# Kernel optimization log

Hardware: AMD Instinct MI355X
Metric: run time of the kernel (lower is better)

The kernel has to match this reference:

```python
"""Hybrid streaming-encoder block (Hymba-style parallel head groups).

Per layer:
  h = h + 1/2 * SwiGLU(RMSNorm(h))                      (macaron half-step FFN #1)
  u = RMSNorm(h) @ W_in                                  (one combined projection, columns split among head groups)
  a = DSA sparse attention (indexer top-k, gathered keys, partial rotary, chunk-causal)
  r = RWKV-7 time mixing (data-dependent decay, generalized delta-rule vector state)
  h = h + concat([a, r]) @ W_out                        (one output projection)
  h = h + 1/2 * SwiGLU(RMSNorm(h))                      (macaron half-step FFN #2)
final RMSNorm.

Input x: (BATCH, SEQ, D_MODEL) float32.  Output: (BATCH, SEQ, D_MODEL).
"""
import jax, jax.numpy as jnp
from jax import lax
import numpy as np

D_MODEL = 2048
BATCH = 1
SEQ = 16384
DEPTH = 1

CHUNK = 64
Q_BLOCK = 128
ROPE_THETA = 500000.0
ROPE_FRACTION = 4
NORM_EPS = 1e-6

ATTN_HEAD_DIM = 128
ATTN_WIDTH = D_MODEL // 2
ATTN_HEADS = ATTN_WIDTH // ATTN_HEAD_DIM
ATTN_KV_HEADS = max(1, ATTN_HEADS // 4)
KV_WIDTH = ATTN_KV_HEADS * ATTN_HEAD_DIM
IDX_HEADS = 8
IDX_HEAD_DIM = 64
TOPK_MAX = 256

RWKV_HEAD_DIM = 64
RWKV_WIDTH = D_MODEL - ATTN_WIDTH
RWKV_HEADS = RWKV_WIDTH // RWKV_HEAD_DIM
DECAY_LORA = 64
ICLR_LORA = 64
GATE_LORA = 64
GN_EPS = 64e-5

MIX_WIDTH = ATTN_WIDTH + RWKV_WIDTH
D_FF = 5632

PROJ_SPLITS = (ATTN_WIDTH, KV_WIDTH, KV_WIDTH,
               IDX_HEADS * IDX_HEAD_DIM, IDX_HEAD_DIM, IDX_HEADS,
               RWKV_WIDTH, RWKV_WIDTH, RWKV_WIDTH,
               DECAY_LORA, ICLR_LORA, GATE_LORA)
PROJ_WIDTH = sum(PROJ_SPLITS)


def rms_norm(x, g):
    x32 = x.astype(jnp.float32)
    y = x32 * lax.rsqrt(jnp.mean(x32 * x32, axis=-1, keepdims=True) + NORM_EPS)
    return (y * g.astype(jnp.float32)).astype(x.dtype)


def swiglu(x, w_gate, w_up, w_down):
    return (jax.nn.silu(x @ w_gate) * (x @ w_up)) @ w_down


def rope_partial(x, pos):
    dh = x.shape[-1]
    rot = dh // ROPE_FRACTION
    half = rot // 2
    inv_freq = ROPE_THETA ** (-(jnp.arange(half, dtype=jnp.float32) * 2.0 / rot))
    ang = pos.astype(jnp.float32)[:, None] * inv_freq[None, :]
    cos = jnp.cos(ang)[None, :, None, :]
    sin = jnp.sin(ang)[None, :, None, :]
    x32 = x.astype(jnp.float32)
    x1, x2, rest = x32[..., :half], x32[..., half:rot], x32[..., rot:]
    out = jnp.concatenate([x1 * cos - x2 * sin, x2 * cos + x1 * sin, rest], axis=-1)
    return out.astype(x.dtype)


def split_columns(u):
    idx = [int(v) for v in np.cumsum(PROJ_SPLITS)[:-1]]
    return jnp.split(u, idx, axis=-1)


def dsa_attention(q, k, v, qi, ki, wi):
    '''q: [B,S,H,Dh] (roped), k/v: [B,S,G,Dh] (k roped), qi: [B,S,HI,DI], ki: [B,S,DI], wi: [B,S,HI].
    Indexer I[t,s] = sum_h w[t,h] relu(qi[t,h].ki[s]); each query keeps the top-k chunk-causally
    admissible keys and attends over the gathered keys only. Returns [B,S,ATTN_WIDTH].'''
    B, S = q.shape[0], q.shape[1]
    G, R, Dh = ATTN_KV_HEADS, ATTN_HEADS // ATTN_KV_HEADS, ATTN_HEAD_DIM
    k_sel = min(TOPK_MAX, S // 4)
    nblk = S // Q_BLOCK
    key_chunk = jnp.arange(S) // CHUNK
    idx_scale = (IDX_HEADS ** -0.5) * (IDX_HEAD_DIM ** -0.5)
    att_scale = Dh ** -0.5
    ki32 = ki.astype(jnp.float32)

    def to_blocks(a):
        return jnp.moveaxis(a.reshape((B, nblk, Q_BLOCK) + a.shape[2:]), 1, 0)

    qb = to_blocks(q.reshape(B, S, G, R, Dh))
    qib = to_blocks(qi)
    wib = to_blocks(wi)
    tb = jnp.arange(S).reshape(nblk, Q_BLOCK)

    def block(args):
        q_blk, qi_blk, wi_blk, t_blk = args
        s_idx = jnp.einsum('bqhd,bsd->bqhs', qi_blk.astype(jnp.float32), ki32)
        score = jnp.einsum('bqh,bqhs->bqs', wi_blk.astype(jnp.float32) * idx_scale,
                           jax.nn.relu(s_idx))
        q_chunk = t_blk // CHUNK
        admissible = key_chunk[None, :] <= q_chunk[:, None]
        score = jnp.where(admissible[None], score, -jnp.inf)
        _, sel = lax.top_k(score, k_sel)
        valid = (sel // CHUNK) <= q_chunk[None, :, None]
        k_g = jax.vmap(lambda kb, ib: kb[ib])(k, sel)
        v_g = jax.vmap(lambda vb, ib: vb[ib])(v, sel)
        s = jnp.einsum('bqgrd,bqngd->bqgrn', q_blk.astype(jnp.float32),
                       k_g.astype(jnp.float32)) * att_scale
        s = jnp.where(valid[:, :, None, None, :], s, -jnp.inf)
        p = jax.nn.softmax(s, axis=-1)
        o = jnp.einsum('bqgrn,bqngd->bqgrd', p, v_g.astype(jnp.float32))
        return o.astype(q.dtype)

    out = lax.map(block, (qb, qib, wib, tb))
    return jnp.moveaxis(out, 0, 1).reshape(B, S, ATTN_WIDTH)


def token_shift_lerp(p, mu):
    prev = jnp.pad(p, ((0, 0), (1, 0), (0, 0)))[:, :-1]
    return p + (prev - p) * mu


def rwkv7_time_mix(r_p, k_p, v_p, wd_p, ad_p, gd_p, mu_r, mu_k, mu_v, mu_w, mu_a, mu_g,
                   w0, w2, a0, a2, g2, k_k, k_a, r_k, gn_gain, gn_bias):
    '''RWKV-7 time mixing on the RWKV head group. Inputs [B,S,*]; returns [B,S,RWKV_WIDTH].'''
    B, S = r_p.shape[0], r_p.shape[1]
    H, N = RWKV_HEADS, RWKV_HEAD_DIM
    dt = r_p.dtype
    r = token_shift_lerp(r_p, mu_r)
    k = token_shift_lerp(k_p, mu_k)
    v = token_shift_lerp(v_p, mu_v)
    xw = token_shift_lerp(wd_p, mu_w)
    xa = token_shift_lerp(ad_p, mu_a)
    xg = token_shift_lerp(gd_p, mu_g)

    w = -jax.nn.softplus(-(w0 + jnp.tanh(xw) @ w2)) - 0.5
    decay = jnp.exp(-jnp.exp(w.astype(jnp.float32)))
    a = jax.nn.sigmoid((a0 + xa @ a2).astype(jnp.float32))
    g = jax.nn.sigmoid(xg) @ g2

    hd = lambda t: t.reshape(B, S, H, N).astype(jnp.float32)
    r, k, v, a, decay = hd(r), hd(k), hd(v), hd(a), hd(decay)
    kk = k * k_k.reshape(H, N).astype(jnp.float32)
    kk = kk / jnp.maximum(jnp.sqrt(jnp.sum(kk * kk, axis=-1, keepdims=True)), 1e-12)
    k = k * (1.0 + (a - 1.0) * k_a.reshape(H, N).astype(jnp.float32))

    def step(state, xs):
        r_t, w_t, k_t, v_t, a_t, b_t = xs
        sa = jnp.einsum('bhvk,bhk->bhv', state, a_t)
        state = (state * w_t[:, :, None, :] + sa[..., None] * b_t[:, :, None, :]
                 + v_t[..., None] * k_t[:, :, None, :])
        y_t = jnp.einsum('bhvk,bhk->bhv', state, r_t)
        return state, y_t

    tf = lambda t: jnp.moveaxis(t, 1, 0)
    state0 = jnp.zeros((B, H, N, N), jnp.float32)
    _, y = lax.scan(step, state0, (tf(r), tf(decay), tf(k), tf(v), tf(-kk), tf(kk * a)))
    y = jnp.moveaxis(y, 0, 1)

    mean = jnp.mean(y, axis=-1, keepdims=True)
    var = jnp.mean(jnp.square(y - mean), axis=-1, keepdims=True)
    y = ((y - mean) * lax.rsqrt(var + GN_EPS)).reshape(B, S, RWKV_WIDTH)
    y = y * gn_gain.astype(jnp.float32) + gn_bias.astype(jnp.float32)
    bonus = jnp.sum(r * k * r_k.astype(jnp.float32), axis=-1, keepdims=True) * v
    y = y + bonus.reshape(B, S, RWKV_WIDTH)
    return (y * g.astype(jnp.float32)).astype(dt)


def setup_inputs(seed: int = 0) -> dict:
    key = jax.random.key(seed)
    ks = iter(jax.random.split(key, 40))
    L, D, F = DEPTH, D_MODEL, D_FF
    nrm = lambda shape, scale: jax.random.normal(next(ks), shape, jnp.float32) * scale
    gain = lambda shape: 1.0 + nrm(shape, 0.02)
    unif = lambda shape, lo, hi: jax.random.uniform(next(ks), shape, jnp.float32, lo, hi)
    return {
        'x': nrm((BATCH, SEQ, D), 1.0),
        'ffn1_norm': gain((L, D)),
        'ffn1_w_gate': nrm((L, D, F), D ** -0.5),
        'ffn1_w_up': nrm((L, D, F), D ** -0.5),
        'ffn1_w_down': nrm((L, F, D), F ** -0.5),
        'mix_norm': gain((L, D)),
        'w_in': nrm((L, D, PROJ_WIDTH), D ** -0.5),
        'w_out': nrm((L, MIX_WIDTH, D), MIX_WIDTH ** -0.5),
        'rwkv_mu_r': unif((L, RWKV_WIDTH), 0.0, 1.0),
        'rwkv_mu_k': unif((L, RWKV_WIDTH), 0.0, 1.0),
        'rwkv_mu_v': unif((L, RWKV_WIDTH), 0.0, 1.0),
        'rwkv_mu_w': unif((L, DECAY_LORA), 0.0, 1.0),
        'rwkv_mu_a': unif((L, ICLR_LORA), 0.0, 1.0),
        'rwkv_mu_g': unif((L, GATE_LORA), 0.0, 1.0),
        'rwkv_w0': unif((L, RWKV_WIDTH), -6.5, -1.5),
        'rwkv_w2': nrm((L, DECAY_LORA, RWKV_WIDTH), 0.1 * DECAY_LORA ** -0.5),
        'rwkv_a0': nrm((L, RWKV_WIDTH), 0.1),
        'rwkv_a2': nrm((L, ICLR_LORA, RWKV_WIDTH), 0.1 * ICLR_LORA ** -0.5),
        'rwkv_g2': nrm((L, GATE_LORA, RWKV_WIDTH), GATE_LORA ** -0.5),
        'rwkv_k_k': 0.85 + nrm((L, RWKV_WIDTH), 0.02),
        'rwkv_k_a': gain((L, RWKV_WIDTH)),
        'rwkv_r_k': nrm((L, RWKV_HEADS, RWKV_HEAD_DIM), 0.1),
        'rwkv_gn_gain': gain((L, RWKV_WIDTH)),
        'rwkv_gn_bias': nrm((L, RWKV_WIDTH), 0.02),
        'ffn2_norm': gain((L, D)),
        'ffn2_w_gate': nrm((L, D, F), D ** -0.5),
        'ffn2_w_up': nrm((L, D, F), D ** -0.5),
        'ffn2_w_down': nrm((L, F, D), F ** -0.5),
        'final_norm': gain((D,)),
    }


def reference(x, ffn1_norm, ffn1_w_gate, ffn1_w_up, ffn1_w_down, mix_norm, w_in, w_out,
              rwkv_mu_r, rwkv_mu_k, rwkv_mu_v, rwkv_mu_w, rwkv_mu_a, rwkv_mu_g,
              rwkv_w0, rwkv_w2, rwkv_a0, rwkv_a2, rwkv_g2, rwkv_k_k, rwkv_k_a, rwkv_r_k,
              rwkv_gn_gain, rwkv_gn_bias, ffn2_norm, ffn2_w_gate, ffn2_w_up, ffn2_w_down,
              final_norm):
    B, S, _ = x.shape
    pos = jnp.arange(S)
    h = x
    for l in range(DEPTH):
        h = h + 0.5 * swiglu(rms_norm(h, ffn1_norm[l]), ffn1_w_gate[l], ffn1_w_up[l], ffn1_w_down[l])

        u = rms_norm(h, mix_norm[l]) @ w_in[l]
        q, k, v, qi, ki, wi, rr, rk, rv, wd, ad, gd = split_columns(u)

        q = rope_partial(q.reshape(B, S, ATTN_HEADS, ATTN_HEAD_DIM), pos)
        k = rope_partial(k.reshape(B, S, ATTN_KV_HEADS, ATTN_HEAD_DIM), pos)
        v = v.reshape(B, S, ATTN_KV_HEADS, ATTN_HEAD_DIM)
        qi = rope_partial(qi.reshape(B, S, IDX_HEADS, IDX_HEAD_DIM), pos)
        ki = rope_partial(ki.reshape(B, S, 1, IDX_HEAD_DIM), pos)[:, :, 0]
        attn_out = dsa_attention(q, k, v, qi, ki, wi)

        rwkv_out = rwkv7_time_mix(rr, rk, rv, wd, ad, gd,
                                  rwkv_mu_r[l], rwkv_mu_k[l], rwkv_mu_v[l],
                                  rwkv_mu_w[l], rwkv_mu_a[l], rwkv_mu_g[l],
                                  rwkv_w0[l], rwkv_w2[l], rwkv_a0[l], rwkv_a2[l], rwkv_g2[l],
                                  rwkv_k_k[l], rwkv_k_a[l], rwkv_r_k[l],
                                  rwkv_gn_gain[l], rwkv_gn_bias[l])

        h = h + jnp.concatenate([attn_out, rwkv_out], axis=-1) @ w_out[l]

        h = h + 0.5 * swiglu(rms_norm(h, ffn2_norm[l]), ffn2_w_gate[l], ffn2_w_up[l], ffn2_w_down[l])
    return rms_norm(h, final_norm)
```

## Files before the change

### kernel.hip

```cpp
#include <hip/hip_runtime.h>
#include <hip/hip_cooperative_groups.h>
#include <cstdio>
#include <cstdint>
#include <cmath>
namespace cg = cooperative_groups;

#define LAS __attribute__((address_space(3)))
typedef unsigned short bf16_t;
typedef short bf16x8 __attribute__((ext_vector_type(8)));
typedef float f32x4 __attribute__((ext_vector_type(4)));
typedef float f32x2 __attribute__((ext_vector_type(2)));
typedef float f32x16 __attribute__((ext_vector_type(16)));
typedef unsigned u32x4 __attribute__((ext_vector_type(4)));
typedef unsigned u32x2 __attribute__((ext_vector_type(2)));

constexpr int S = 16384, DM = 2048, FF = 5632, PW = 5384, PWP = 5632;
constexpr int NTHR = 512, NWAVES = 8;
constexpr int URR = 0, URK = 1024, URV = 2048, UWD = 3072, UAD = 3136, UGD = 3200, NG1 = 3328, UQ = 3328, UK = 4352, UV = 4608, UQI = 4864, UKI = 5376, UWI = 5440, NG2 = 2304;
static_assert(NG1 + NG2 == 5632, "in-proj column groups");
constexpr float NORM_EPS = 1e-6f, GN_EPS = 64e-5f;
constexpr size_t MiB = 1u << 20;
constexpr size_t WS_U = 0;
constexpr size_t WS_XN = 176 * MiB;
constexpr size_t WS_WB = 240 * MiB;
// ... 23 lines not shown
}

template <int CTRL, int ROWMASK> __device__ __forceinline__ float dppf_m(float oldv, float v) {
    return __builtin_bit_cast(float, __builtin_amdgcn_update_dpp(__builtin_bit_cast(int, oldv), __builtin_bit_cast(int, v), CTRL, ROWMASK, 0xF, false));
}
__device__ __forceinline__ float wave_sum(float v) {
    v += dppf<0xB1>(v); v += dppf<0x4E>(v); v += dppf<0x141>(v); v += dppf<0x140>(v);
    v += dppf_m<0x142, 0xA>(0.f, v);
    v += dppf_m<0x143, 0xC>(0.f, v);
    return __builtin_bit_cast(float, __builtin_amdgcn_readlane(__builtin_bit_cast(int, v), 63));
}
__device__ __forceinline__ float wave_max(float v) {
    v = fmaxf(v, dppf<0xB1>(v)); v = fmaxf(v, dppf<0x4E>(v)); v = fmaxf(v, dppf<0x141>(v)); v = fmaxf(v, dppf<0x140>(v));
    v = fmaxf(v, dppf_m<0x142, 0xA>(v, v));
    v = fmaxf(v, dppf_m<0x143, 0xC>(v, v));
    return __builtin_bit_cast(float, __builtin_amdgcn_readlane(__builtin_bit_cast(int, v), 63));
}
namespace pg8 {
constexpr int BM = 256, BK = 64, HALF = 128, HTB = HALF * BK * 2, STAGE_BYTES = 8 * HTB, NXCD = 8, WGM = 4;
__host__ __device__ __forceinline__ int lds_byte(int r, int c) { const int st = (r >> 4) * 2 + (c >> 5), rr = r & 15, cc = c & 31, ob = rr * 64 + cc * 2; return st * 1024 + (ob ^ (((ob >> 9) & 1) << 5)); }
__host__ __device__ __forceinline__ void stage_rc(int b, int& R, int& C) { const int st = b / 1024, sb = b % 1024, swz = sb ^ (((sb >> 9) & 1) << 5); R = (st >> 1) * 16 + swz / 64; C = (st & 1) * 32 + (swz % 64) / 2; }
__host__ __device__ __forceinline__ int perm32(int rho) { const int n = rho >> 4, i = rho & 15; return 8 * (i >> 2) + 4 * n + (i & 3); }
struct Unit { int pm, pn; };
struct Gemm { const bf16_t* A; const bf16_t* Bt; int M, N, K; };
struct StaticOrder {
    int nM, nN, nwg, G, c;
    __host__ __device__ void init(int M, int N, int G_, int c_) { nM = M / BM; nN = N / BM; nwg = nM * nN; G = G_; c = c_; }
    __host__ __device__ bool next(int i, Unit& u) const {
        const long L = (long)i * G + c; if (L >= nwg) return false;
        int wgid = (int)L; { const int q = nwg / NXCD, r = nwg % NXCD, xcd = wgid % NXCD, off = wgid / NXCD; wgid = (xcd < r ? xcd * (q + 1) : r * (q + 1) + (xcd - r) * q) + off; }
        const int nig = WGM * nN, gid = wgid / nig, fm = gid * WGM, gsz = (nM - fm) < WGM ? (nM - fm) : WGM;
        u.pm = fm + ((wgid % nig) % gsz); u.pn = (wgid % nig) / gsz; return true;
    }
};
__device__ __forceinline__ unsigned cvt_pk_bf16(float lo, float hi) { unsigned r; asm volatile("v_cvt_pk_bf16_f32 %0, %1, %2" : "=v"(r) : "v"(lo), "v"(hi)); return r; }

struct EpiBf16 {
    bf16_t* O; int ldc;
    __device__ __forceinline__ void operator()(const f32x4 (&acc)[2][2][4][2], const Unit& u, int wr, int wc, int fr, int fq) const {
        const int row0 = u.pm * BM + wr * 64 + fr, col0 = u.pn * BM + wc * 32 + 8 * fq;
#pragma unroll
        for (int ai = 0; ai < 2; ++ai)
#pragma unroll
            for (int m = 0; m < 4; ++m) { bf16_t* rowp = O + (size_t)(row0 + ai * HALF + m * 16) * ldc + col0;
#pragma unroll
                for (int bj = 0; bj < 2; ++bj) { const f32x4 v0 = acc[ai][bj][m][0], v1 = acc[ai][bj][m][1];
                    u32x4 w; w.x = cvt_pk_bf16(v0[0], v0[1]); w.y = cvt_pk_bf16(v0[2], v0[3]); w.z = cvt_pk_bf16(v1[0], v1[1]); w.w = cvt_pk_bf16(v1[2], v1[3]);
                    *(u32x4*)(rowp + bj * HALF) = w; } }
    }
};
struct EpiSwiglu {
    bf16_t* O; int ldc;
    __device__ __forceinline__ void operator()(const f32x4 (&acc)[2][2][4][2], const Unit& u, int wr, int wc, int fr, int fq) const {
        const int row0 = u.pm * BM + wr * 64 + fr, col0 = (u.pn * BM + wc * 32) / 2 + 4 * fq;
#pragma unroll
        for (int ai = 0; ai < 2; ++ai)
#pragma unroll
            for (int m = 0; m < 4; ++m) { bf16_t* rowp = O + (size_t)(row0 + ai * HALF + m * 16) * ldc + col0;
#pragma unroll
                for (int bj = 0; bj < 2; ++bj) { const f32x4 g = acc[ai][bj][m][0], up = acc[ai][bj][m][1];
                    float a[4];
#pragma unroll
                    for (int e = 0; e < 4; ++e) a[e] = g[e] * __builtin_amdgcn_rcpf(1.f + __expf(-g[e])) * up[e];
                    u32x2 w; w.x = cvt_pk_bf16(a[0], a[1]); w.y = cvt_pk_bf16(a[2], a[3]);
                    *(u32x2*)(rowp + bj * (HALF / 2)) = w; } }
    }
};
struct EpiResF32 {
    const float* base; float* out; int ldc; float scale;
    __device__ __forceinline__ void operator()(const f32x4 (&acc)[2][2][4][2], const Unit& u, int wr, int wc, int fr, int fq) const {
        const int row0 = u.pm * BM + wr * 64 + fr, col0 = u.pn * BM + wc * 32 + 8 * fq;
#pragma unroll
        for (int ai = 0; ai < 2; ++ai)
#pragma unroll
            for (int m = 0; m < 4; ++m) { const size_t ro = (size_t)(row0 + ai * HALF + m * 16) * ldc + col0;
#pragma unroll
                for (int bj = 0; bj < 2; ++bj) {
                    const f32x4 b0 = *(const f32x4*)(base + ro + bj * HALF), b1 = *(const f32x4*)(base + ro + bj * HALF + 4);
                    *(f32x4*)(out + ro + bj * HALF) = b0 + acc[ai][bj][m][0] * scale;
                    *(f32x4*)(out + ro + bj * HALF + 4) = b1 + acc[ai][bj][m][1] * scale; } }
    }
};

#ifndef PG8_SP2
#define PG8_SP2 false
#endif
template <class Epi, class Sched, bool SP2 = PG8_SP2>
__device__ __forceinline__ void gemm_phase(LAS unsigned char* lds, const Gemm g, const Sched& S, const Epi& E) {
    const int tid = threadIdx.x, wid = __builtin_amdgcn_readfirstlane(tid >> 6), lane = tid & 63, wr = wid >> 2, wc = wid & 3, fr = lane & 15, fq = lane >> 4;
    const int K = g.K, nt = K / BK;
    unsigned voffA[2], voffB[2];
#pragma unroll
    for (int i = 0; i < 2; ++i) { int R, C; stage_rc(tid * 16 + i * 8192, R, C); const int Rb = (R & ~31) + perm32(R & 31);
        voffA[i] = (unsigned)(R * K + C) * 2u; voffB[i] = (unsigned)(Rb * K + C) * 2u; }
    const size_t kstep = (size_t)(BK * 2);
    const size_t hstep = (size_t)HALF * K * 2;
    const size_t tstep = 2 * hstep;
    const unsigned ldsw = (unsigned)wid * 1024u;
    const int aoff = lds_byte(wr * 64 + fr, fq * 8), boff = lds_byte(wc * 32 + fr, fq * 8);
#define PG8_SA(b, h) (((b) * 2 + (h)) * HTB)
#define PG8_SB(b, h) ((4 + (b) * 2 + (h)) * HTB)
#define PG8_STAGE(bufoff, gbase, voff) do { _Pragma("unroll") for (int _i = 0; _i < 2; ++_i) \
        __builtin_amdgcn_global_load_lds((const unsigned*)((const char*)(gbase) + (voff)[_i]), (LAS unsigned*)(lds + (bufoff) + ldsw + _i * 8192), 16, 0, 0); } while (0)
#define PG8_LDA(dst, b, h) do { _Pragma("unroll") for (int m = 0; m < 4; ++m) _Pragma("unroll") for (int k = 0; k < 2; ++k) dst[m][k] = *(const LAS bf16x8*)(lds + PG8_SA(b, h) + aoff + m * 2048 + k * 1024); } while (0)
#define PG8_LDB(dst, b, h) do { _Pragma("unroll") for (int n = 0; n < 2; ++n) _Pragma("unroll") for (int k = 0; k < 2; ++k) dst[n][k] = *(const LAS bf16x8*)(lds + PG8_SB(b, h) + boff + n * 2048 + k * 1024); } while (0)
#define PG8_MMA(ai, bj, At, Bt) do { __builtin_amdgcn_s_setprio(1); _Pragma("unroll") for (int m = 0; m < 4; ++m) _Pragma("unroll") for (int n = 0; n < 2; ++n) _Pragma("unroll") for (int k = 0; k < 2; ++k) \
        acc[ai][bj][m][n] = __builtin_amdgcn_mfma_f32_16x16x32_bf16(Bt[n][k], At[m][k], acc[ai][bj][m][n], 0, 0, 0); __builtin_amdgcn_s_setprio(0); } while (0)
#define PG8_WAIT_V(n) asm volatile("s_waitcnt vmcnt(" #n ")" ::: "memory")
#define PG8_WAIT_L(n) asm volatile("s_waitcnt lgkmcnt(" #n ")" ::: "memory")
#define PG8_BAR __builtin_amdgcn_s_barrier()
#define PG8_SCHED __builtin_amdgcn_sched_barrier(0)
    Unit cur, nxt; int ui = 0;
    if (!S.next(0, cur)) return;
    f32x4 acc[2][2][4][2];
#pragma unroll
    for (int a = 0; a < 2; ++a)
#pragma unroll
        for (int b = 0; b < 2; ++b)
#pragma unroll
            for (int m = 0; m < 4; ++m)
#pragma unroll
                for (int n = 0; n < 2; ++n) acc[a][b][m][n] = (f32x4){0.f, 0.f, 0.f, 0.f};
    bf16x8 At[4][2], B0[2][2], B1[2][2];
    const char* cA = (const char*)g.A + (size_t)cur.pm * tstep; const char* cB = (const char*)g.Bt + (size_t)cur.pn * tstep;
    if constexpr (SP2) {
    PG8_STAGE(PG8_SB(0, 0), cB, voffB); PG8_STAGE(PG8_SB(0, 1), cB + hstep, voffB); PG8_STAGE(PG8_SA(0, 0), cA, voffA); PG8_STAGE(PG8_SA(0, 1), cA + hstep, voffA);
    if (wr == 1) PG8_BAR;
    PG8_WAIT_V(2); PG8_BAR;
    PG8_STAGE(PG8_SB(1, 0), cB + kstep, voffB); PG8_STAGE(PG8_SA(1, 0), cA + kstep, voffA); PG8_STAGE(PG8_SB(1, 1), cB + hstep + kstep, voffB);
    PG8_WAIT_V(6); PG8_BAR;
    } else {
    PG8_STAGE(PG8_SB(0, 0), cB, voffB); PG8_STAGE(PG8_SA(0, 0), cA, voffA); PG8_STAGE(PG8_SB(0, 1), cB + hstep, voffB); PG8_STAGE(PG8_SA(0, 1), cA + hstep, voffA);
    if (wr == 1) PG8_BAR;
    PG8_WAIT_V(4); PG8_BAR;
    PG8_STAGE(PG8_SB(1, 0), cB + kstep, voffB); PG8_STAGE(PG8_SA(1, 0), cA + kstep, voffA); PG8_STAGE(PG8_SB(1, 1), cB + hstep + kstep, voffB);
    PG8_WAIT_V(6); PG8_BAR;
    }
    for (;;) {
        const bool has_next = S.next(ui + 1, nxt);
        const char* nA = has_next ? (const char*)g.A + (size_t)nxt.pm * tstep : cA; const char* nB = has_next ? (const char*)g.Bt + (size_t)nxt.pn * tstep : cB;
        for (int t = 0; t < nt; t += 2) {
            const bool last = (t == nt - 2);
            const char* a1 = cA + (size_t)(t + 1) * kstep;
            const char* a2 = last ? nA : cA + (size_t)(t + 2) * kstep; const char* b2 = last ? nB : cB + (size_t)(t + 2) * kstep;
            const char* a3 = a2 + kstep; const char* b3 = b2 + kstep;
            if constexpr (SP2) {
            PG8_LDB(B0, 0, 0); PG8_LDB(B1, 0, 1); PG8_SCHED; PG8_LDA(At, 0, 0); PG8_STAGE(PG8_SA(1, 1), a1 + hstep, voffA);
            PG8_WAIT_V(8); PG8_WAIT_L(0); PG8_BAR; PG8_MMA(0, 0, At, B0); PG8_MMA(0, 1, At, B1); PG8_BAR; PG8_SCHED;
            PG8_LDA(At, 0, 1); PG8_STAGE(PG8_SB(0, 0), b2, voffB); PG8_STAGE(PG8_SB(0, 1), b2 + hstep, voffB); PG8_STAGE(PG8_SA(0, 0), a2, voffA);
            PG8_WAIT_V(8); PG8_WAIT_L(0); PG8_BAR; PG8_MMA(1, 0, At, B0); PG8_MMA(1, 1, At, B1); PG8_BAR; PG8_SCHED;
            PG8_LDB(B0, 1, 0); PG8_LDB(B1, 1, 1); PG8_SCHED; PG8_LDA(At, 1, 0); PG8_STAGE(PG8_SA(0, 1), a2 + hstep, voffA);
            PG8_WAIT_V(8); PG8_WAIT_L(0); PG8_BAR; PG8_MMA(0, 0, At, B0); PG8_MMA(0, 1, At, B1); PG8_BAR; PG8_SCHED;
            PG8_LDA(At, 1, 1); PG8_STAGE(PG8_SB(1, 0), b3, voffB); PG8_STAGE(PG8_SB(1, 1), b3 + hstep, voffB); PG8_STAGE(PG8_SA(1, 0), a3, voffA);
            PG8_WAIT_V(8); PG8_WAIT_L(0); PG8_BAR; PG8_MMA(1, 0, At, B0); PG8_MMA(1, 1, At, B1); PG8_BAR; PG8_SCHED;
            } else {
            PG8_LDB(B0, 0, 0); PG8_SCHED; PG8_LDA(At, 0, 0); PG8_STAGE(PG8_SA(1, 1), a1 + hstep, voffA);
            PG8_WAIT_L(8); PG8_BAR; PG8_WAIT_L(0); PG8_MMA(0, 0, At, B0); PG8_BAR; PG8_SCHED;
            PG8_LDB(B1, 0, 1); PG8_STAGE(PG8_SB(0, 0), b2, voffB);
            PG8_BAR; PG8_WAIT_L(0); PG8_MMA(0, 1, At, B1); PG8_BAR;
            PG8_LDA(At, 0, 1); PG8_STAGE(PG8_SA(0, 0), a2, voffA);
            PG8_BAR; PG8_WAIT_L(0); PG8_MMA(1, 0, At, B0); PG8_BAR; PG8_SCHED;
            PG8_STAGE(PG8_SB(0, 1), b2 + hstep, voffB);
            PG8_WAIT_V(6); PG8_BAR; PG8_MMA(1, 1, At, B1); PG8_BAR;
            PG8_LDB(B0, 1, 0); PG8_SCHED; PG8_LDA(At, 1, 0); PG8_STAGE(PG8_SA(0, 1), a2 + hstep, voffA);
            PG8_WAIT_L(8); PG8_BAR; PG8_WAIT_L(0); PG8_MMA(0, 0, At, B0); PG8_BAR; PG8_SCHED;
            PG8_LDB(B1, 1, 1); PG8_STAGE(PG8_SB(1, 0), b3, voffB);
            PG8_BAR; PG8_WAIT_L(0); PG8_MMA(0, 1, At, B1); PG8_BAR;
            PG8_LDA(At, 1, 1); PG8_STAGE(PG8_SA(1, 0), a3, voffA);
            PG8_BAR; PG8_WAIT_L(0); PG8_MMA(1, 0, At, B0); PG8_BAR; PG8_SCHED;
            PG8_STAGE(PG8_SB(1, 1), b3 + hstep, voffB);
            PG8_WAIT_V(6); PG8_BAR; PG8_MMA(1, 1, At, B1); PG8_BAR;
            }
        }
        if (wr == 0) PG8_BAR;
        E(acc, cur, wr, wc, fr, fq);
        if (!has_next) break;
#pragma unroll
        for (int a = 0; a < 2; ++a)
#pragma unroll
            for (int b = 0; b < 2; ++b)
#pragma unroll
                for (int m = 0; m < 4; ++m)
#pragma unroll
                    for (int n = 0; n < 2; ++n) acc[a][b][m][n] = (f32x4){0.f, 0.f, 0.f, 0.f};
        cur = nxt; cA = nA; cB = nB; ++ui;
        if (wr == 1) PG8_BAR;
    }
    PG8_WAIT_V(0);
    PG8_BAR;
#undef PG8_SA
#undef PG8_SB
#undef PG8_STAGE
#undef PG8_LDA
#undef PG8_LDB
#undef PG8_MMA
#undef PG8_WAIT_V
#undef PG8_WAIT_L
#undef PG8_BAR
#undef PG8_SCHED
}
}

struct Args { const float* in[29]; float* out; unsigned char* ws; float inv32[16]; float inv16[8]; int ph_lo, ph_hi; };

struct Frame {
    LAS unsigned char* lds;
    int tid, lane, wave, G, bid;
    unsigned char* ws;
};

#define LDS_WAIT() asm volatile("s_waitcnt lgkmcnt(0)" ::: "memory")

template <int MODE>
__device__ __forceinline__ void transpose_item(const float* W, const float* W2, int K, int Nsrc, int Ndst, bf16_t* WT, LAS float* scr, int item, int lane) {
    const int nblk = Ndst / 64, kb = item / nblk, nb = item % nblk, k0 = 64 * kb, n0 = 64 * nb;
    const int c4 = lane & 15, r4 = lane >> 4;
    const float* src; bool ok = true; int lcol;
    if (MODE == 0) { src = W + n0 + 4 * c4; ok = (n0 + 4 * c4) < Nsrc; lcol = 4 * c4; }
    else if (MODE == 2) {
        const int n = n0 + 4 * c4; int sc = -1; if (n < 3264) sc = 2120 + n; else if (n >= 3328 && n < 3328 + 2120) sc = n - 3328;
        ok = sc >= 0; src = W + (ok ? sc : 0); lcol = 4 * c4; }
    else if (MODE == 3) { const int n = n0 + 4 * c4; ok = n < 2120; src = W + (ok ? n : 0); lcol = 4 * c4; }
    else { const int t = c4 >> 3, g = c4 & 7; src = (t ? W2 : W) + n0 / 2 + 4 * g; lcol = 8 * g + 4 * t; }
    f32x4 v[16];
#pragma unroll
    for (int i = 0; i < 16; ++i) v[i] = ok ? *(const f32x4*)(src + (size_t)(k0 + 4 * i + r4) * Nsrc) : (f32x4){0.f, 0.f, 0.f, 0.f};
#pragma unroll
    for (int i = 0; i < 16; ++i) { LAS float* d = scr + (4 * i + r4) * 65 + lcol; d[0] = v[i].x; d[1] = v[i].y; d[2] = v[i].z; d[3] = v[i].w; }
    LDS_WAIT(); asm volatile("" ::: "memory");
    const int c = lane & 7;
#pragma unroll
    for (int j = 0; j < 8; ++j) { const int n = (lane >> 3) + 8 * j; const LAS float* sp = scr + (8 * c) * 65 + n;
        u32x4 o; o.x = pk2(sp[0 * 65], sp[1 * 65]); o.y = pk2(sp[2 * 65], sp[3 * 65]); o.z = pk2(sp[4 * 65], sp[5 * 65]); o.w = pk2(sp[6 * 65], sp[7 * 65]);
        *(u32x4*)(WT + (size_t)(n0 + n) * K + k0 + 8 * c) = o; }
    LDS_WAIT(); asm volatile("" ::: "memory");
}
template <int MODE>
__device__ __forceinline__ void convert_weight(Frame& F, const float* W, const float* W2, int K, int Nsrc, int Ndst, bf16_t* WT) {
    LAS float* scr = (LAS float*)(F.lds + F.wave * 17408);
    const int gw = F.bid * NWAVES + F.wave, NGW = F.G * NWAVES, nitems = (K / 64) * (Ndst / 64);
    for (int it = gw; it < nitems; it += NGW) transpose_item<MODE>(W, W2, K, Nsrc, Ndst, WT, scr, it, F.lane);
}
template <bool OUT_BF16>
__device__ __forceinline__ void rmsnorm_rows(Frame& F, const float* X, const float* gain, void* O) {
    const int gw = F.bid * NWAVES + F.wave, NGW = F.G * NWAVES;
    f32x4 gv[8];
#pragma unroll
    for (int j = 0; j < 8; ++j) gv[j] = ((const f32x4*)gain)[F.lane + 64 * j];
    for (int m = gw; m < S; m += NGW) {
        const f32x4* xr = (const f32x4*)(X + (size_t)m * DM) + F.lane;
        f32x4 v[8]; float s = 0.f;
#pragma unroll
        for (int j = 0; j < 8; ++j) { v[j] = xr[64 * j]; s += (v[j].x * v[j].x + v[j].y * v[j].y) + (v[j].z * v[j].z + v[j].w * v[j].w); }
        const float rs = 1.f / sqrtf(wave_sum(s) * (1.f / DM) + NORM_EPS);
        if (OUT_BF16) {
// ... 479 lines not shown
                        oacc[db] = __builtin_amdgcn_mfma_f32_16x16x32_bf16(vf, pf, oacc[db], 0, 0, 0);
                    }
                }
                if (col < 4) {
#pragma unroll
                    for (int db = 0; db < 8; ++db) { u32x2 o; o.x = pk2(oacc[db][0], oacc[db][1]); o.y = pk2(oacc[db][2], oacc[db][3]);
                        *(u32x2*)(MIX + (size_t)t * DM + 128 * (4 * g + col) + 16 * db + 4 * kq) = o; }
                }
            }
#undef DSA_GATHER
#undef DSA_PUT
        }
    }
}

__device__ __forceinline__ void post_phase(Frame& F, const Args& a) {
    const bf16_t* U = (const bf16_t*)(F.ws + WS_U);
    bf16_t* MIX = (bf16_t*)(F.ws + WS_XN);
    const bf16_t* Vb = (const bf16_t*)(F.ws + WS_V); const float* BON = (const float*)(F.ws + WS_BON);
    const float *mu_g = a.in[13], *g2 = a.in[18], *gng = a.in[22], *gnb = a.in[23];
    LAS float* xg = (LAS float*)F.lds;
    constexpr int TT = 16;
    const int c0 = 2 * F.tid;
    const bool upper = (F.lane & 32) != 0; const int hd = 2 * F.wave + (upper ? 1 : 0);
    const f32x2 ggv = *(const f32x2*)(gng + c0), gbv = *(const f32x2*)(gnb + c0);
    for (int tile = F.bid; tile < S / TT; tile += F.G) {
        const int t0 = tile * TT;
        __syncthreads();
        for (int e = F.tid; e < TT * 64; e += NTHR) {
            const int tt = e >> 6, d = e & 63, t = t0 + tt;
            const float cur = bf2f(U[(size_t)t * PWP + UGD + d]); const float prv = t > 0 ? bf2f(U[(size_t)(t - 1) * PWP + UGD + d]) : 0.f;
            xg[tt * 64 + d] = sigmoidf_(cur + (prv - cur) * mu_g[d]);
        }
        __syncthreads();
        f32x2 gg[TT];
#pragma unroll
        for (int tt = 0; tt < TT; ++tt) gg[tt] = (f32x2){0.f, 0.f};
        for (int d = 0; d < 64; d += 4) {
            f32x2 wv[4];
#pragma unroll
            for (int q = 0; q < 4; ++q) wv[q] = *(const f32x2*)(g2 + (d + q) * 1024 + c0);
#pragma unroll
            for (int tt = 0; tt < TT; ++tt) { const f32x4 xv = *(const LAS f32x4*)(xg + tt * 64 + d);
#pragma unroll
                for (int q = 0; q < 4; ++q) gg[tt] += wv[q] * xv[q]; }
        }
        LAS float* gl = xg + 16 * 64;
#pragma unroll
        for (int tt = 0; tt < TT; ++tt) *(LAS f32x2*)(gl + tt * 1024 + c0) = gg[tt];
#pragma unroll 4
        for (int tt = 0; tt < TT; ++tt) {
            const int t = t0 + tt; const float* yrow = (const float*)((const unsigned char*)U + (size_t)t * (PWP * 2) + URR * 2);
            const f32x2 y = *(const f32x2*)(yrow + c0);
            const unsigned vq = *(const unsigned*)(Vb + (size_t)t * 1024 + c0);
            const float mean = half_sum(y.x + y.y, upper) * (1.f / 64.f); const f32x2 dlt = y - mean;
            const float var = half_sum(dlt.x * dlt.x + dlt.y * dlt.y, upper) * (1.f / 64.f);
            f32x2 o = dlt * (1.f / sqrtf(var + GN_EPS)) * ggv + gbv;
            o += (f32x2){bflo(vq), bfhi(vq)} * BON[t * 16 + hd];
            o = o * *(const LAS f32x2*)(gl + tt * 1024 + c0);
            *(unsigned*)(MIX + (size_t)t * DM + 1024 + c0) = pk2(o.x, o.y);
        }
    }
}

__device__ __forceinline__ void light_grid_barrier(unsigned* ctr, unsigned target) {
    __syncthreads();
    if (threadIdx.x == 0) {
        __threadfence();
        __hip_atomic_fetch_add(ctr, 1u, __ATOMIC_RELAXED, __HIP_MEMORY_SCOPE_AGENT);
        while (__hip_atomic_load(ctr, __ATOMIC_RELAXED, __HIP_MEMORY_SCOPE_AGENT) < target) __builtin_amdgcn_s_sleep(2);
        __threadfence();
    }
    __syncthreads();
}
constexpr int NPHASE = 13;
__global__ void __launch_bounds__(NTHR, 2) fwd_kernel(Args a) {
    extern __shared__ __attribute__((aligned(16))) unsigned char lds_raw[];
    Frame F; F.lds = (LAS unsigned char*)lds_raw; F.tid = threadIdx.x; F.lane = F.tid & 63; F.wave = __builtin_amdgcn_readfirstlane(F.tid >> 6); F.G = gridDim.x; F.bid = blockIdx.x; F.ws = a.ws;
    cg::grid_group grid = cg::this_grid();
    volatile LAS unsigned* xst = (volatile LAS unsigned*)(F.lds + LDS_BYTES - 64);
    if (F.tid < 4) xst[F.tid] = 0u;
    __syncthreads();
    const XcdBarrier xbar = xcd_barrier_post((unsigned*)(F.ws + WS_CTL + 4096), xst, (unsigned)F.G, true);
    const XcdBarrier xbar2 = xcd_barrier_post((unsigned*)(F.ws + WS_CTL + 20480), xst + 2, (unsigned)(F.G - 64), F.bid >= 64);
    const int lo = a.ph_lo, hi = a.ph_hi;
#define IN(k) (lo <= (k) && (k) < hi)
    unsigned nbar = 0; unsigned* barw = (unsigned*)(F.ws + WS_CTL + 256);
    if (lo < 0) grid.sync();
#define SEAM(k) do { if (IN(k) && IN((k) + 1)) xcd_barrier(xbar); } while (0)
    bf16_t* ACT = (bf16_t*)(F.ws + WS_U); bf16_t* XN = (bf16_t*)(F.ws + WS_XN);
    bf16_t* WGU = (bf16_t*)(F.ws + WS_WB); bf16_t* WDN = (bf16_t*)(F.ws + WS_WB2); bf16_t* WOUT = (bf16_t*)(F.ws + WS_WOUT);
    if (IN(0)) {
        if (F.bid == 0 && F.tid == 0) *(unsigned*)(F.ws + WS_CTL) = 0u;
        convert_weight<1>(F, a.in[2], a.in[3], DM, FF, 2 * FF, WGU);
        convert_weight<0>(F, a.in[4], nullptr, FF, DM, DM, WDN);
        rmsnorm_rows<true>(F, a.in[0], a.in[1], XN);
    }
    SEAM(0);
    if (IN(1)) { pg8::Gemm g{XN, WGU, S, 2 * FF, DM}; pg8::StaticOrder So; So.init(S, 2 * FF, F.G, F.bid); pg8::EpiSwiglu E{ACT, FF}; pg8::gemm_phase(F.lds, g, So, E); }
#if defined(PROBE_REPG)
    grid.sync();
    if (IN(1)) { pg8::Gemm g{XN, WGU, S, 2 * FF, DM}; pg8::StaticOrder So; So.init(S, 2 * FF, F.G, F.bid); pg8::EpiSwiglu E{ACT, FF}; pg8::gemm_phase(F.lds, g, So, E); }
#endif
    SEAM(1);
    if (IN(2)) { pg8::Gemm g{ACT, WDN, S, DM, FF}; pg8::StaticOrder So; So.init(S, DM, F.G, F.bid); pg8::EpiResF32 E{a.in[0], a.out, DM, 0.5f}; pg8::gemm_phase(F.lds, g, So, E); }
    SEAM(2);
    if (IN(3)) {
        convert_weight<2>(F, a.in[6], nullptr, DM, PW, NG1, (bf16_t*)(F.ws + WS_KV2));
        convert_weight<3>(F, a.in[6], nullptr, DM, PW, NG2, (bf16_t*)(F.ws + WS_WIN2));
        convert_weight<0>(F, a.in[7], nullptr, DM, DM, DM, WOUT);
        rmsnorm_rows<true>(F, a.out, a.in[5], XN);
    }
#if defined(PROBE_REPC)
    grid.sync();
    if (IN(3)) {
        convert_weight<2>(F, a.in[6], nullptr, DM, PW, NG1, (bf16_t*)(F.ws + WS_KV2));
        convert_weight<3>(F, a.in[6], nullptr, DM, PW, NG2, (bf16_t*)(F.ws + WS_WIN2));
        convert_weight<0>(F, a.in[7], nullptr, DM, DM, DM, WOUT);
        rmsnorm_rows<true>(F, a.out, a.in[5], XN);
    }
#endif
    SEAM(3);
    constexpr int M1 = 16 * 256, T1 = M1 / 16;
    constexpr int NG1A = 3072;
    if (IN(4)) {
        const bf16_t* WIN1 = (const bf16_t*)(F.ws + WS_KV2);
        if (F.bid < 192) { pg8::Gemm g{XN, WIN1, M1, NG1A, DM}; pg8::StaticOrder So; So.init(M1, NG1A, 192, F.bid); pg8::EpiBf16 E{ACT, PWP}; pg8::gemm_phase(F.lds, g, So, E); }
        else { pg8::Gemm g{XN, WIN1 + (size_t)NG1A * DM, S, 256, DM}; pg8::StaticOrder So; So.init(S, 256, F.G - 192, F.bid - 192); pg8::EpiBf16 E{ACT + NG1A, PWP}; pg8::gemm_phase(F.lds, g, So, E); }
    }
    SEAM(4);
    if (IN(5)) prep_rwkv(F, a, 0, T1, F.bid, F.G);
    SEAM(5);
    if (IN(6)) {
        unsigned* shw = (unsigned*)(F.ws + WS_CTL + 20480); const int nsh = F.G - 64;
        if (F.bid < 64) { rwkv_scan(F, F.bid, shw, 2u, (M1 / RW_TB - 4) & ~1); xcd_wait(shw, 4u); }
        else {
            { pg8::Gemm g{XN + (size_t)M1 * DM, (const bf16_t*)(F.ws + WS_KV2), S - M1, NG1A, DM}; pg8::StaticOrder So; So.init(S - M1, NG1A, nsh, F.bid - 64); pg8::EpiBf16 E{ACT + (size_t)M1 * PWP, PWP}; pg8::gemm_phase(F.lds, g, So, E); }
            xcd_barrier(xbar2);
            prep_rwkv(F, a, T1, S / 16, F.bid - 64, nsh);
            xcd_barrier(xbar2);
            { pg8::Gemm g{XN, (const bf16_t*)(F.ws + WS_WIN2), S, NG2, DM}; pg8::StaticOrder So; So.init(S, NG2, nsh, F.bid - 64); pg8::EpiBf16 E{ACT + NG1, PWP}; pg8::gemm_phase(F.lds, g, So, E); }
            xcd_barrier(xbar2);
            prep_rope(F, a, F.bid - 64, nsh);
            xcd_barrier(xbar2);
        }
        dsa_phase(F);
    }
#if defined(PROBE_REP6)
    grid.sync(); if (F.bid == 0 && F.tid == 0) *(unsigned*)(F.ws + WS_CTL) = 0u; grid.sync();
#if PROBE_REP6 == 1
    if (IN(6)) { if (F.bid < 64) rwkv_scan(F, F.bid); dsa_phase(F); }
#elif PROBE_REP6 == 2
    if (IN(6)) { if (F.bid < 64) rwkv_scan(F, F.bid); }
#elif PROBE_REP6 == 3
    if (IN(6)) { dsa_phase(F); }
#else
    if (IN(6)) { dsa_phase(F); }
#endif
#endif
    SEAM(6);
    if (IN(7)) post_phase(F, a);
    SEAM(7);
    if (IN(8)) { pg8::Gemm g{XN, WOUT, S, DM, DM}; pg8::StaticOrder So; So.init(S, DM, F.G, F.bid); pg8::EpiResF32 E{a.out, a.out, DM, 1.0f}; pg8::gemm_phase(F.lds, g, So, E); }
    SEAM(8);
    if (IN(9)) {
        convert_weight<1>(F, a.in[25], a.in[26], DM, FF, 2 * FF, WGU);
        convert_weight<0>(F, a.in[27], nullptr, FF, DM, DM, WDN);
        rmsnorm_rows<true>(F, a.out, a.in[24], XN);
    }
    SEAM(9);
    if (IN(10)) { pg8::Gemm g{XN, WGU, S, 2 * FF, DM}; pg8::StaticOrder So; So.init(S, 2 * FF, F.G, F.bid); pg8::EpiSwiglu E{ACT, FF}; pg8::gemm_phase(F.lds, g, So, E); }
    SEAM(10);
    if (IN(11)) { pg8::Gemm g{ACT, WDN, S, DM, FF}; pg8::StaticOrder So; So.init(S, DM, F.G, F.bid); pg8::EpiResF32 E{a.out, a.out, DM, 0.5f}; pg8::gemm_phase(F.lds, g, So, E); }
    SEAM(11);
    if (IN(12)) rmsnorm_rows<false>(F, a.out, a.in[28], a.out);
#undef IN
#undef SEAM
}


#ifndef MK_MULTI
#define MK_MULTI 0
#endif
extern "C" void kernel_launch(void* const* d_in, const int* in_sizes, int n_in, void* d_out, int out_size, void* d_ws, size_t ws_size, hipStream_t stream) {
    static int grid = 0;
    if (grid == 0) {
        if (n_in != 29 || out_size != S * DM || ws_size < WS_END) { fprintf(stderr, "kernel_launch: unexpected shapes n_in %d out %d ws %zu\n", n_in, out_size, ws_size); grid = -1; return; }
        int dev = 0, cus = 0, per_cu = 0;
        (void)hipGetDevice(&dev); (void)hipDeviceGetAttribute(&cus, hipDeviceAttributeMultiprocessorCount, dev);
        if (hipFuncSetAttribute((const void*)fwd_kernel, hipFuncAttributeMaxDynamicSharedMemorySize, LDS_BYTES) != hipSuccess) { fprintf(stderr, "kernel_launch: hipFuncSetAttribute failed\n"); grid = -1; return; }
        (void)hipOccupancyMaxActiveBlocksPerMultiprocessor(&per_cu, (const void*)fwd_kernel, NTHR, LDS_BYTES);
        if (per_cu < 1) per_cu = 1;
        (void)hipGetLastError();
        grid = cus * per_cu;
        fprintf(stderr, "kernel_launch: grid %d (cus %d per_cu %d)\n", grid, cus, per_cu);
    }
    if (grid < 0) return;
    (void)hipMemsetAsync((char*)d_ws + WS_CTL, 0, 65536, stream);
    Args a{};
    for (int i = 0; i < 29; ++i) a.in[i] = (const float*)d_in[i];
    a.out = (float*)d_out; a.ws = (unsigned char*)d_ws;
    for (int i = 0; i < 16; ++i) a.inv32[i] = powf(500000.0f, -((float)i * 2.0f / 32.0f));
    for (int i = 0; i < 8; ++i) a.inv16[i] = powf(500000.0f, -((float)i * 2.0f / 16.0f));
#if MK_MULTI
    for (int p = 0; p < NPHASE; ++p) { a.ph_lo = p; a.ph_hi = p + 1; hipLaunchKernelGGL(fwd_kernel, dim3(grid), dim3(NTHR), LDS_BYTES, stream, a); }
#else
    a.ph_lo = 0; a.ph_hi = NPHASE;
    void* args[] = {&a};
    hipError_t e = hipLaunchCooperativeKernel((const void*)fwd_kernel, dim3(grid), dim3(NTHR), args, LDS_BYTES, stream);
    if (e != hipSuccess) fprintf(stderr, "cooperative launch failed: %s (grid %d)\n", hipGetErrorString(e), grid);
#endif
}
```

Baseline: 4.499 ms.

## Spread RWKV scan blocks across XCDs and make split-B GEMM schedule default

The 64 RWKV scan workgroups were blocks 0-63. They now take two block slots out of every eight (bid&7 < 2), which spreads them evenly across the XCDs that blocks are round-robined onto. The remaining blocks are renumbered contiguously for the overlapped GEMM, prep and rope work, so each XCD's L2 serves a similar mix of scan and GEMM traffic. The GEMM main loop also drops the compile-time switch and always uses the variant that loads both B halves before the MMAs. That variant has fewer barriers per step but needs more registers live at once.

Measured after the change: 4.382 ms. 1.03x faster.

```diff
diff --git a/kernel.hip b/kernel.hip
--- a/kernel.hip
+++ b/kernel.hip
@@ -129,10 +129,7 @@
     }
 };
 
-#ifndef PG8_SP2
-#define PG8_SP2 false
-#endif
-template <class Epi, class Sched, bool SP2 = PG8_SP2>
+template <class Epi, class Sched>
 __device__ __forceinline__ void gemm_phase(LAS unsigned char* lds, const Gemm g, const Sched& S, const Epi& E) {
     const int tid = threadIdx.x, wid = __builtin_amdgcn_readfirstlane(tid >> 6), lane = tid & 63, wr = wid >> 2, wc = wid & 3, fr = lane & 15, fq = lane >> 4;
     const int K = g.K, nt = K / BK;
@@ -170,19 +167,11 @@
                 for (int n = 0; n < 2; ++n) acc[a][b][m][n] = (f32x4){0.f, 0.f, 0.f, 0.f};
     bf16x8 At[4][2], B0[2][2], B1[2][2];
     const char* cA = (const char*)g.A + (size_t)cur.pm * tstep; const char* cB = (const char*)g.Bt + (size_t)cur.pn * tstep;
-    if constexpr (SP2) {
     PG8_STAGE(PG8_SB(0, 0), cB, voffB); PG8_STAGE(PG8_SB(0, 1), cB + hstep, voffB); PG8_STAGE(PG8_SA(0, 0), cA, voffA); PG8_STAGE(PG8_SA(0, 1), cA + hstep, voffA);
     if (wr == 1) PG8_BAR;
     PG8_WAIT_V(2); PG8_BAR;
     PG8_STAGE(PG8_SB(1, 0), cB + kstep, voffB); PG8_STAGE(PG8_SA(1, 0), cA + kstep, voffA); PG8_STAGE(PG8_SB(1, 1), cB + hstep + kstep, voffB);
     PG8_WAIT_V(6); PG8_BAR;
-    } else {
-    PG8_STAGE(PG8_SB(0, 0), cB, voffB); PG8_STAGE(PG8_SA(0, 0), cA, voffA); PG8_STAGE(PG8_SB(0, 1), cB + hstep, voffB); PG8_STAGE(PG8_SA(0, 1), cA + hstep, voffA);
-    if (wr == 1) PG8_BAR;
-    PG8_WAIT_V(4); PG8_BAR;
-    PG8_STAGE(PG8_SB(1, 0), cB + kstep, voffB); PG8_STAGE(PG8_SA(1, 0), cA + kstep, voffA); PG8_STAGE(PG8_SB(1, 1), cB + hstep + kstep, voffB);
-    PG8_WAIT_V(6); PG8_BAR;
-    }
     for (;;) {
         const bool has_next = S.next(ui + 1, nxt);
         const char* nA = has_next ? (const char*)g.A + (size_t)nxt.pm * tstep : cA; const char* nB = has_next ? (const char*)g.Bt + (size_t)nxt.pn * tstep : cB;
@@ -191,7 +180,6 @@
             const char* a1 = cA + (size_t)(t + 1) * kstep;
             const char* a2 = last ? nA : cA + (size_t)(t + 2) * kstep; const char* b2 = last ? nB : cB + (size_t)(t + 2) * kstep;
             const char* a3 = a2 + kstep; const char* b3 = b2 + kstep;
-            if constexpr (SP2) {
             PG8_LDB(B0, 0, 0); PG8_LDB(B1, 0, 1); PG8_SCHED; PG8_LDA(At, 0, 0); PG8_STAGE(PG8_SA(1, 1), a1 + hstep, voffA);
             PG8_WAIT_V(8); PG8_WAIT_L(0); PG8_BAR; PG8_MMA(0, 0, At, B0); PG8_MMA(0, 1, At, B1); PG8_BAR; PG8_SCHED;
             PG8_LDA(At, 0, 1); PG8_STAGE(PG8_SB(0, 0), b2, voffB); PG8_STAGE(PG8_SB(0, 1), b2 + hstep, voffB); PG8_STAGE(PG8_SA(0, 0), a2, voffA);
@@ -200,24 +188,6 @@
             PG8_WAIT_V(8); PG8_WAIT_L(0); PG8_BAR; PG8_MMA(0, 0, At, B0); PG8_MMA(0, 1, At, B1); PG8_BAR; PG8_SCHED;
             PG8_LDA(At, 1, 1); PG8_STAGE(PG8_SB(1, 0), b3, voffB); PG8_STAGE(PG8_SB(1, 1), b3 + hstep, voffB); PG8_STAGE(PG8_SA(1, 0), a3, voffA);
             PG8_WAIT_V(8); PG8_WAIT_L(0); PG8_BAR; PG8_MMA(1, 0, At, B0); PG8_MMA(1, 1, At, B1); PG8_BAR; PG8_SCHED;
-            } else {
-            PG8_LDB(B0, 0, 0); PG8_SCHED; PG8_LDA(At, 0, 0); PG8_STAGE(PG8_SA(1, 1), a1 + hstep, voffA);
-            PG8_WAIT_L(8); PG8_BAR; PG8_WAIT_L(0); PG8_MMA(0, 0, At, B0); PG8_BAR; PG8_SCHED;
-            PG8_LDB(B1, 0, 1); PG8_STAGE(PG8_SB(0, 0), b2, voffB);
-            PG8_BAR; PG8_WAIT_L(0); PG8_MMA(0, 1, At, B1); PG8_BAR;
-            PG8_LDA(At, 0, 1); PG8_STAGE(PG8_SA(0, 0), a2, voffA);
-            PG8_BAR; PG8_WAIT_L(0); PG8_MMA(1, 0, At, B0); PG8_BAR; PG8_SCHED;
-            PG8_STAGE(PG8_SB(0, 1), b2 + hstep, voffB);
-            PG8_WAIT_V(6); PG8_BAR; PG8_MMA(1, 1, At, B1); PG8_BAR;
-            PG8_LDB(B0, 1, 0); PG8_SCHED; PG8_LDA(At, 1, 0); PG8_STAGE(PG8_SA(0, 1), a2 + hstep, voffA);
-            PG8_WAIT_L(8); PG8_BAR; PG8_WAIT_L(0); PG8_MMA(0, 0, At, B0); PG8_BAR; PG8_SCHED;
-            PG8_LDB(B1, 1, 1); PG8_STAGE(PG8_SB(1, 0), b3, voffB);
-            PG8_BAR; PG8_WAIT_L(0); PG8_MMA(0, 1, At, B1); PG8_BAR;
-            PG8_LDA(At, 1, 1); PG8_STAGE(PG8_SA(1, 0), a3, voffA);
-            PG8_BAR; PG8_WAIT_L(0); PG8_MMA(1, 0, At, B0); PG8_BAR; PG8_SCHED;
-            PG8_STAGE(PG8_SB(1, 1), b3 + hstep, voffB);
-            PG8_WAIT_V(6); PG8_BAR; PG8_MMA(1, 1, At, B1); PG8_BAR;
-            }
         }
         if (wr == 0) PG8_BAR;
         E(acc, cur, wr, wc, fr, fq);
@@ -863,7 +833,9 @@
     if (F.tid < 4) xst[F.tid] = 0u;
     __syncthreads();
     const XcdBarrier xbar = xcd_barrier_post((unsigned*)(F.ws + WS_CTL + 4096), xst, (unsigned)F.G, true);
-    const XcdBarrier xbar2 = xcd_barrier_post((unsigned*)(F.ws + WS_CTL + 20480), xst + 2, (unsigned)(F.G - 64), F.bid >= 64);
+    const bool is_scan = (F.bid & 7) < 2;
+    const int scan_idx = (F.bid >> 3) * 2 + (F.bid & 7), sh_idx = (F.bid >> 3) * 6 + ((F.bid & 7) - 2);
+    const XcdBarrier xbar2 = xcd_barrier_post((unsigned*)(F.ws + WS_CTL + 20480), xst + 2, (unsigned)(F.G - 64), !is_scan);
     const int lo = a.ph_lo, hi = a.ph_hi;
 #define IN(k) (lo <= (k) && (k) < hi)
     unsigned nbar = 0; unsigned* barw = (unsigned*)(F.ws + WS_CTL + 256);
@@ -914,15 +886,15 @@
     SEAM(5);
     if (IN(6)) {
         unsigned* shw = (unsigned*)(F.ws + WS_CTL + 20480); const int nsh = F.G - 64;
-        if (F.bid < 64) { rwkv_scan(F, F.bid, shw, 2u, (M1 / RW_TB - 4) & ~1); xcd_wait(shw, 4u); }
+        if (is_scan) { rwkv_scan(F, scan_idx, shw, 2u, (M1 / RW_TB - 4) & ~1); xcd_wait(shw, 4u); }
         else {
-            { pg8::Gemm g{XN + (size_t)M1 * DM, (const bf16_t*)(F.ws + WS_KV2), S - M1, NG1A, DM}; pg8::StaticOrder So; So.init(S - M1, NG1A, nsh, F.bid - 64); pg8::EpiBf16 E{ACT + (size_t)M1 * PWP, PWP}; pg8::gemm_phase(F.lds, g, So, E); }
+            { pg8::Gemm g{XN + (size_t)M1 * DM, (const bf16_t*)(F.ws + WS_KV2), S - M1, NG1A, DM}; pg8::StaticOrder So; So.init(S - M1, NG1A, nsh, sh_idx); pg8::EpiBf16 E{ACT + (size_t)M1 * PWP, PWP}; pg8::gemm_phase(F.lds, g, So, E); }
             xcd_barrier(xbar2);
-            prep_rwkv(F, a, T1, S / 16, F.bid - 64, nsh);
+            prep_rwkv(F, a, T1, S / 16, sh_idx, nsh);
             xcd_barrier(xbar2);
-            { pg8::Gemm g{XN, (const bf16_t*)(F.ws + WS_WIN2), S, NG2, DM}; pg8::StaticOrder So; So.init(S, NG2, nsh, F.bid - 64); pg8::EpiBf16 E{ACT + NG1, PWP}; pg8::gemm_phase(F.lds, g, So, E); }
+            { pg8::Gemm g{XN, (const bf16_t*)(F.ws + WS_WIN2), S, NG2, DM}; pg8::StaticOrder So; So.init(S, NG2, nsh, sh_idx); pg8::EpiBf16 E{ACT + NG1, PWP}; pg8::gemm_phase(F.lds, g, So, E); }
             xcd_barrier(xbar2);
-            prep_rope(F, a, F.bid - 64, nsh);
+            prep_rope(F, a, sh_idx, nsh);
             xcd_barrier(xbar2);
         }
         dsa_phase(F);
```
